# Optimization experiments

Hardware: AMD Instinct MI355X
Metric: run time of the kernel (lower is better)

The kernel has to match this reference:

```python
"""Hybrid bidirectional encoder trunk (DEPTH layers) applied to two request batches with shared weights.

Inputs:
  x_prompt (BATCH, SEQ, D_MODEL), x_sample (DEC_BATCH, DEC_SEQ, D_MODEL), plus per-layer stacked weights.
Outputs:
  (y_prompt (BATCH, SEQ, D_MODEL), y_sample (DEC_BATCH, DEC_SEQ, D_MODEL)).

Per layer (sandwich RMSNorm around every sub-layer):
  x += 0.5 * post(SwiGLU_1(pre(x)))                      # macaron half-step FFN
  x += post(Mix(pre(x)))                                 # parallel gated token mixers
  x += 0.5 * post(SwiGLU_2(pre(x)))                      # macaron half-step FFN
Mix(u): one combined input projection -> [A: GQA + qk-RMSNorm + 2-D axial rotary,
  B: 2-D neighbourhood attention with relative-position bias, C: bidirectional chunked GLA,
  per-branch sigmoid gates]; each branch projected to D_MODEL, gated sum, one output projection.
"""
import jax, jax.numpy as jnp
from jax import lax
import numpy as np

D_MODEL = 2048
BATCH = 16
SEQ = 2048
DEPTH = 4
DEC_BATCH = 8
DEC_SEQ = 2048

GRID_W = 64
HEAD_DIM = 128
A_Q = D_MODEL // 2
A_HEADS = A_Q // HEAD_DIM
A_KV_HEADS = A_HEADS // 4
A_GROUP = A_HEADS // A_KV_HEADS
A_KV = A_KV_HEADS * HEAD_DIM
ROPE_THETA = 10000.0
Q_BLOCK = 128
B_W = D_MODEL // 4
B_HEADS = B_W // HEAD_DIM
NA_ROWS = 8
NA_COLS = 16
C_V = D_MODEL // 4
C_HEADS = 4
C_DV = C_V // C_HEADS
C_DK = C_DV // 2
C_K = C_HEADS * C_DK
C_RANK = 16
C_TAU = 16.0
C_CHUNK = 64
D_FF = 5632
EPS = 1e-6
N_BRANCH = 3

SPLITS = (A_Q, A_KV, A_KV,
          B_W, B_W, B_W,
          C_K, C_K, C_V, C_V,
          C_RANK, C_RANK,
          D_MODEL, D_MODEL, D_MODEL)
N_IN = sum(SPLITS)
SPLIT_IDX = tuple(int(i) for i in np.cumsum(SPLITS)[:-1])


def rms_norm(x, gain):
    x32 = x.astype(jnp.float32)
    y = x32 * lax.rsqrt(jnp.mean(x32 * x32, axis=-1, keepdims=True) + EPS)
    return (y * gain.astype(jnp.float32)).astype(x.dtype)


def swiglu(x, w_in, w_out):
    g, u = jnp.split(x @ w_in, 2, axis=-1)
    return (jax.nn.silu(g) * u) @ w_out


def axial_rope(n_tok):
    t = jnp.arange(n_tok)
    pos_r = (t // GRID_W).astype(jnp.float32)
    pos_c = (t % GRID_W).astype(jnp.float32)
    half = HEAD_DIM // 2
    inv = ROPE_THETA ** (-jnp.arange(0, half, 2, dtype=jnp.float32) / half)
    ang = jnp.concatenate([pos_r[:, None] * inv, pos_c[:, None] * inv], axis=-1)
    return jnp.cos(ang), jnp.sin(ang)


def apply_rope(x, cos, sin):
    xp = x.astype(jnp.float32).reshape(*x.shape[:-1], HEAD_DIM // 2, 2)
    x1, x2 = xp[..., 0], xp[..., 1]
    c = cos[None, :, None, :]
    s = sin[None, :, None, :]
    out = jnp.stack([x1 * c - x2 * s, x1 * s + x2 * c], axis=-1)
    return out.reshape(x.shape).astype(x.dtype)


def mixer_a(q, k, v, qk_gain, cos, sin):
    bsz, n_tok, _ = q.shape
    q = q.reshape(bsz, n_tok, A_HEADS, HEAD_DIM)
    k = k.reshape(bsz, n_tok, A_KV_HEADS, HEAD_DIM)
    v = v.reshape(bsz, n_tok, A_KV_HEADS, HEAD_DIM)
    q = apply_rope(rms_norm(q, qk_gain[0]), cos, sin)
    k = apply_rope(rms_norm(k, qk_gain[1]), cos, sin)
    n_blk = n_tok // Q_BLOCK
    qb_all = q.reshape(bsz, n_blk, Q_BLOCK, A_KV_HEADS, A_GROUP, HEAD_DIM).transpose(1, 0, 2, 3, 4, 5)
    scale = HEAD_DIM ** -0.5

    def block(qb):
        s = jnp.einsum('bqkgd,bskd->bkgqs', qb, k, preferred_element_type=jnp.float32) * scale
        p = jax.nn.softmax(s, axis=-1).astype(v.dtype)
        return jnp.einsum('bkgqs,bskd->bqkgd', p, v)

    o = lax.map(block, qb_all)
    return o.transpose(1, 0, 2, 3, 4, 5).reshape(bsz, n_tok, A_Q)


def mixer_b(q, k, v, rpb):
    bsz, n_tok, _ = q.shape
    rows = n_tok // GRID_W
    wr = min(NA_ROWS, rows)
    q = q.reshape(bsz, rows, GRID_W, B_HEADS, HEAD_DIM) * (HEAD_DIM ** -0.5)
    k = k.reshape(bsz, rows, GRID_W, B_HEADS, HEAD_DIM)
    v = v.reshape(bsz, rows, GRID_W, B_HEADS, HEAD_DIM)
    cols = jnp.arange(GRID_W)
    col_start = jnp.clip(cols - NA_COLS // 2, 0, GRID_W - NA_COLS)
    col_idx = col_start[:, None] + jnp.arange(NA_COLS)[None, :]
    dc = col_idx - cols[:, None] + (NA_COLS - 1)

    def row_block(r):
        rs = jnp.clip(r - wr // 2, 0, rows - wr)
        kb = lax.dynamic_slice_in_dim(k, rs, wr, axis=1)
        vb = lax.dynamic_slice_in_dim(v, rs, wr, axis=1)
        kw = kb[:, :, col_idx]
        vw = vb[:, :, col_idx]
        dr = rs + jnp.arange(wr) - r + (NA_ROWS - 1)
        bias = rpb[:, dr[:, None, None], dc[None, :, :]]
        qr = lax.dynamic_index_in_dim(q, r, axis=1, keepdims=False)
        s = jnp.einsum('bqhd,bwqjhd->bhqwj', qr, kw, preferred_element_type=jnp.float32)
        s = s + bias.transpose(0, 2, 1, 3)[None].astype(jnp.float32)
        p = jax.nn.softmax(s.reshape(bsz, B_HEADS, GRID_W, wr * NA_COLS), axis=-1)
        p = p.reshape(bsz, B_HEADS, GRID_W, wr, NA_COLS).astype(v.dtype)
        return jnp.einsum('bhqwj,bwqjhd->bqhd', p, vw)

    o = lax.map(row_block, jnp.arange(rows))
    return o.transpose(1, 0, 2, 3, 4).reshape(bsz, n_tok, B_W)


def gla_scan(q, k, v, g):
    bsz, n_tok, n_h, dk = q.shape
    dv = v.shape[-1]
    n_ch = n_tok // C_CHUNK

    def to_chunks(t):
        return t.reshape(bsz, n_ch, C_CHUNK, n_h, t.shape[-1]).transpose(1, 0, 3, 2, 4)

    mask = jnp.tril(jnp.ones((C_CHUNK, C_CHUNK), dtype=bool))

    def step(state, inp):
        qi, ki, vi, gi = inp
        b = jnp.cumsum(gi, axis=-2)
        diff = b[:, :, :, None, :] - b[:, :, None, :, :]
        decay = jnp.exp(jnp.where(mask[:, :, None], diff, -jnp.inf))
        attn = jnp.einsum('bhid,bhjd,bhijd->bhij', qi, ki, decay)
        o = jnp.einsum('bhij,bhjv->bhiv', attn, vi) + jnp.einsum('bhid,bhdv->bhiv', qi * jnp.exp(b), state)
        b_last = b[:, :, -1:, :]
        state = jnp.exp(b_last[:, :, 0, :, None]) * state + jnp.einsum('bhjd,bhjv->bhdv', ki * jnp.exp(b_last - b), vi)
        return state, o

    state0 = jnp.zeros((bsz, n_h, dk, dv), jnp.float32)
    _, o = lax.scan(step, state0, (to_chunks(q), to_chunks(k), to_chunks(v), to_chunks(g)))
    return o.transpose(1, 0, 3, 2, 4).reshape(bsz, n_tok, n_h, dv)


def mixer_c(xq, xk, xv, xog, lr_f, lr_b, w_decay, b_decay, onorm):
    bsz, n_tok, _ = xq.shape
    f32 = jnp.float32
    q = xq.astype(f32).reshape(bsz, n_tok, C_HEADS, C_DK) * (C_DK ** -0.5)
    k = xk.astype(f32).reshape(bsz, n_tok, C_HEADS, C_DK)
    v = xv.astype(f32).reshape(bsz, n_tok, C_HEADS, C_DV)

    def log_decay(lr, w2, b2):
        z = lr.astype(f32) @ w2.astype(f32) + b2.astype(f32)
        return (jax.nn.log_sigmoid(z) / C_TAU).reshape(bsz, n_tok, C_HEADS, C_DK)

    g_f = log_decay(lr_f, w_decay[0], b_decay[0])
    g_b = log_decay(lr_b, w_decay[1], b_decay[1])
    flip = lambda t: jnp.flip(t, axis=1)
    o_f = gla_scan(q, k, v, g_f)
    o_b = flip(gla_scan(flip(q), flip(k), flip(v), flip(g_b)))
    o = rms_norm(o_f + o_b, onorm).reshape(bsz, n_tok, C_V)
    o = o * jax.nn.silu(xog.astype(f32))
    return o.astype(xq.dtype)


def token_mixing(u, w_in, gate_bias, qk_norm_a, rpb_b, w_decay_c, b_decay_c, onorm_c,
                 w_br_a, w_br_b, w_br_c, w_out, cos, sin):
    proj = u @ w_in
    (aq, ak, av, bq, bk, bv, cq, ck, cv, cog, clf, clb, ga, gb, gc) = jnp.split(proj, SPLIT_IDX, axis=-1)
    ya = mixer_a(aq, ak, av, qk_norm_a, cos, sin) @ w_br_a
    yb = mixer_b(bq, bk, bv, rpb_b) @ w_br_b
    yc = mixer_c(cq, ck, cv, cog, clf, clb, w_decay_c, b_decay_c, onorm_c) @ w_br_c
    merged = (jax.nn.sigmoid(ga + gate_bias[0]) * ya
              + jax.nn.sigmoid(gb + gate_bias[1]) * yb
              + jax.nn.sigmoid(gc + gate_bias[2]) * yc)
    return merged @ w_out


def trunk(x, norm_gains, w_in, gate_bias, qk_norm_a, rpb_b, w_decay_c, b_decay_c, onorm_c,
          w_br_a, w_br_b, w_br_c, w_out, w_ffn1_in, w_ffn1_out, w_ffn2_in, w_ffn2_out):
    cos, sin = axial_rope(x.shape[1])
    for l in range(DEPTH):
        ng = norm_gains[l]
        x = x + 0.5 * rms_norm(swiglu(rms_norm(x, ng[0]), w_ffn1_in[l], w_ffn1_out[l]), ng[1])
        mix = token_mixing(rms_norm(x, ng[2]), w_in[l], gate_bias[l], qk_norm_a[l], rpb_b[l],
                           w_decay_c[l], b_decay_c[l], onorm_c[l], w_br_a[l], w_br_b[l], w_br_c[l],
                           w_out[l], cos, sin)
        x = x + rms_norm(mix, ng[3])
        x = x + 0.5 * rms_norm(swiglu(rms_norm(x, ng[4]), w_ffn2_in[l], w_ffn2_out[l]), ng[5])
    return x


def setup_inputs(seed: int = 0) -> dict:
    key = jax.random.key(seed)
    ks = jax.random.split(key, 20)
    f32 = jnp.float32

    def dense(k, shape, fan_in):
        return jax.random.normal(k, shape, f32) * (fan_in ** -0.5)

    return {
        "x_prompt": jax.random.normal(ks[0], (BATCH, SEQ, D_MODEL), f32),
        "x_sample": jax.random.normal(ks[1], (DEC_BATCH, DEC_SEQ, D_MODEL), f32),
        "norm_gains": 1.0 + 0.02 * jax.random.normal(ks[2], (DEPTH, 6, D_MODEL), f32),
        "w_in": dense(ks[3], (DEPTH, D_MODEL, N_IN), D_MODEL),
        "gate_bias": 0.02 * jax.random.normal(ks[4], (DEPTH, N_BRANCH, D_MODEL), f32),
        "qk_norm_a": 1.0 + 0.02 * jax.random.normal(ks[5], (DEPTH, 2, HEAD_DIM), f32),
        "rpb_b": 0.1 * jax.random.normal(ks[6], (DEPTH, B_HEADS, 2 * NA_ROWS - 1, 2 * NA_COLS - 1), f32),
        "w_decay_c": dense(ks[7], (DEPTH, 2, C_RANK, C_K), C_RANK),
        "b_decay_c": 0.1 * jax.random.normal(ks[8], (DEPTH, 2, C_K), f32),
        "onorm_c": 1.0 + 0.02 * jax.random.normal(ks[9], (DEPTH, C_DV), f32),
        "w_br_a": dense(ks[10], (DEPTH, A_Q, D_MODEL), A_Q),
        "w_br_b": dense(ks[11], (DEPTH, B_W, D_MODEL), B_W),
        "w_br_c": dense(ks[12], (DEPTH, C_V, D_MODEL), C_V),
        "w_out": dense(ks[13], (DEPTH, D_MODEL, D_MODEL), D_MODEL),
        "w_ffn1_in": dense(ks[14], (DEPTH, D_MODEL, 2 * D_FF), D_MODEL),
        "w_ffn1_out": dense(ks[15], (DEPTH, D_FF, D_MODEL), D_FF),
        "w_ffn2_in": dense(ks[16], (DEPTH, D_MODEL, 2 * D_FF), D_MODEL),
        "w_ffn2_out": dense(ks[17], (DEPTH, D_FF, D_MODEL), D_FF),
    }


def reference(x_prompt, x_sample, norm_gains, w_in, gate_bias, qk_norm_a, rpb_b, w_decay_c, b_decay_c,
              onorm_c, w_br_a, w_br_b, w_br_c, w_out, w_ffn1_in, w_ffn1_out, w_ffn2_in, w_ffn2_out):
    y_prompt = trunk(x_prompt, norm_gains, w_in, gate_bias, qk_norm_a, rpb_b, w_decay_c, b_decay_c, onorm_c,
                     w_br_a, w_br_b, w_br_c, w_out, w_ffn1_in, w_ffn1_out, w_ffn2_in, w_ffn2_out)
    y_sample = trunk(x_sample, norm_gains, w_in, gate_bias, qk_norm_a, rpb_b, w_decay_c, b_decay_c, onorm_c,
                     w_br_a, w_br_b, w_br_c, w_out, w_ffn1_in, w_ffn1_out, w_ffn2_in, w_ffn2_out)
    return (y_prompt, y_sample)
```

## Files before the change

### kernel.hip

```cpp
#include <hip/hip_runtime.h>
#include <cstdio>
#include <cstdint>
__device__ __forceinline__ void wg_sync() { __builtin_amdgcn_fence(__ATOMIC_RELEASE, "workgroup"); __builtin_amdgcn_s_barrier(); __builtin_amdgcn_fence(__ATOMIC_ACQUIRE, "workgroup"); }
#define __syncthreads() wg_sync()

#ifndef ONE_LAUNCH
#define ONE_LAUNCH 1
#endif
#ifndef WGM_FI
#define WGM_FI 4
#endif
#ifndef WGM_FO
#define WGM_FO 2
#endif
#ifndef WGM_M1
#define WGM_M1 4
#endif
#ifndef WGM_M45
#define WGM_M45 4
#endif
#ifndef ATT_DUP
#define ATT_DUP 0
#endif
#ifndef DUP_MASK
#define DUP_MASK 0u
#endif
#ifndef PHASE_MASK
#define PHASE_MASK 0xFFFFFFFFu
#endif

#define GAS __attribute__((address_space(1)))
#define LAS __attribute__((address_space(3)))
typedef unsigned short bf16_t;
typedef short bf16x8 __attribute__((ext_vector_type(8)));
typedef short s16x4 __attribute__((ext_vector_type(4)));
typedef float f32x4 __attribute__((ext_vector_type(4)));
typedef float f32x2 __attribute__((ext_vector_type(2)));
typedef float f32x16 __attribute__((ext_vector_type(16)));
typedef unsigned u32x4 __attribute__((ext_vector_type(4)));
typedef unsigned u32x2 __attribute__((ext_vector_type(2)));

constexpr int M = 49152;
constexpr int SEQ = 2048, NSEQ = 24;
constexpr int D = 2048, FF = 5632, DEPTH = 4;
constexpr int NPROJ = 4608;
constexpr int NGATE = 6144;
constexpr int NIN = 10784, NIN_PAD = 11008;
constexpr int C_AQ = 0, C_AK = 1024, C_AV = 1280, C_BQ = 1536, C_BK = 2048, C_BV = 2560, C_CQ = 3072, C_CK = 3328, C_CV = 3584, C_OG = 4096;
constexpr int C_OC = 3072;
constexpr float EPS = 1e-6f;

constexpr size_t MiB = 1u << 20;
constexpr size_t WS_CTL = 0, CTL_BYTES = 1 * MiB;
constexpr size_t WS_WIN = 2 * MiB;
constexpr size_t WS_WF1I = 45 * MiB;
constexpr size_t WS_WF1O = 89 * MiB;
constexpr size_t WS_WF2I = 111 * MiB;
constexpr size_t WS_WF2O = 155 * MiB;
constexpr size_t WS_WBRA = 177 * MiB;
constexpr size_t WS_WBRB = 181 * MiB;
constexpr size_t WS_WBRC = 183 * MiB;
constexpr size_t WS_WOUT = 185 * MiB;
constexpr size_t WS_XN = 193 * MiB;
constexpr size_t WS_BIG = 385 * MiB;
constexpr size_t WS_PROJ = WS_BIG;
constexpr size_t WS_GATES = WS_BIG + 432 * MiB;
constexpr size_t WS_LR = WS_BIG + 1008 * MiB;
constexpr size_t WS_H = WS_BIG;
constexpr size_t WS_Y = WS_BIG + 528 * MiB;
constexpr size_t WS_OFB = WS_BIG + 1014 * MiB;
constexpr size_t WS_MG = WS_OFB + 48 * MiB;
constexpr size_t WS_RSTD = WS_MG + 192 * MiB;
constexpr size_t WS_OA = WS_RSTD + 1 * MiB;
constexpr int LDOM = 2048, OM_B = 1024, OM_C = 1536;
constexpr size_t WS_END = WS_OA + 192 * MiB;
constexpr int CW_Q = 32768;
static_assert(WS_Y + (size_t)M * D * 4 <= WS_LR, "Y inside GATES region");
constexpr int CW_BAR = 4096;
constexpr int CW_KRDY = 49152;
constexpr size_t ROPE_OFF = 524288;

__device__ __forceinline__ unsigned cvt_pk_bf16(float lo, float hi) { unsigned r; asm volatile("v_cvt_pk_bf16_f32 %0, %1, %2" : "=v"(r) : "v"(lo), "v"(hi)); return r; }
__device__ __forceinline__ float bflo(unsigned w) { return __uint_as_float(w << 16); }
__device__ __forceinline__ float bfhi(unsigned w) { return __uint_as_float(w & 0xffff0000u); }
__device__ __forceinline__ float bf2f(bf16_t v) { return __uint_as_float(((unsigned)v) << 16); }
__device__ __forceinline__ bf16_t f2bf(float f) { unsigned u = __float_as_uint(f); return (bf16_t)((u + 0x7fffu + ((u >> 16) & 1u)) >> 16); }
template <int CTRL> __device__ __forceinline__ float dpp_f(float v) { return __int_as_float(__builtin_amdgcn_update_dpp(0, __float_as_int(v), CTRL, 0xF, 0xF, true)); }
__device__ __forceinline__ float wave_sum(float v) {
    v += dpp_f<0xB1>(v); v += dpp_f<0x4E>(v); v += dpp_f<0x141>(v); v += dpp_f<0x140>(v);
    const int b = __float_as_int(v);
    return (__int_as_float(__builtin_amdgcn_readlane(b, 0)) + __int_as_float(__builtin_amdgcn_readlane(b, 16))) + (__int_as_float(__builtin_amdgcn_readlane(b, 32)) + __int_as_float(__builtin_amdgcn_readlane(b, 48)));
}
__device__ __forceinline__ float wave_max(float v) {
#pragma unroll
    for (int o = 1; o < 64; o <<= 1) v = fmaxf(v, __shfl_xor(v, o));
    return v;
}
__device__ __forceinline__ int opaque_tid() { int t = threadIdx.x; asm volatile("" : "+v"(t)); return t; }
__device__ __forceinline__ unsigned char* opq(unsigned char* p) { asm volatile("" : "+s"(p)); return p; }
__device__ __forceinline__ const float* lds_ptr(volatile LAS unsigned long long* tab, int i) { const unsigned long long v = tab[i];
    const unsigned lo = __builtin_amdgcn_readfirstlane((unsigned)v), hi = __builtin_amdgcn_readfirstlane((unsigned)(v >> 32)); return (const float*)(((unsigned long long)hi << 32) | lo); }
#define LDS_WAIT() asm volatile("s_waitcnt lgkmcnt(0)" ::: "memory")
#define VM_WAIT() asm volatile("s_waitcnt vmcnt(0)" ::: "memory")

namespace pg8 {
constexpr int BM = 256, BK = 64, HALF = 128, HTB = HALF * BK * 2, STAGE_BYTES = 8 * HTB, NXCD = 8;
__host__ __device__ __forceinline__ int lds_byte(int r, int c) { const int st = (r >> 4) * 2 + (c >> 5), rr = r & 15, cc = c & 31, ob = rr * 64 + cc * 2; return st * 1024 + (ob ^ (((ob >> 9) & 1) << 5)); }
__host__ __device__ __forceinline__ void stage_rc(int b, int& R, int& C) { const int st = b / 1024, sb = b % 1024, swz = sb ^ (((sb >> 9) & 1) << 5); R = (st >> 1) * 16 + swz / 64; C = (st & 1) * 32 + (swz % 64) / 2; }
__host__ __device__ __forceinline__ int perm32(int rho) { const int n = rho >> 4, i = rho & 15; return 8 * (i >> 2) + 4 * n + (i & 3); }

struct Unit { int pm, pn; };
struct Gemm { const bf16_t* A; const bf16_t* Bt; int M, N, K, lda; };

struct StaticOrder {
    int nM, nN, nwg, G, c, WGM;
    __host__ __device__ __forceinline__ void init(int M_, int N_, int G_, int c_, int wgm_ = 4) { nM = M_ / BM; nN = N_ / BM; nwg = nM * nN; G = G_; c = c_; WGM = wgm_; }
    __host__ __device__ bool next(int i, Unit& u) const {
        const long L = (long)i * G + c; if (L >= nwg) return false;
        int wgid = (int)L; { const int q = nwg / NXCD, r = nwg % NXCD, xcd = wgid % NXCD, off = wgid / NXCD; wgid = (xcd < r ? xcd * (q + 1) : r * (q + 1) + (xcd - r) * q) + off; }
        const int nig = WGM * nN, gid = wgid / nig, fm = gid * WGM, gsz = (nM - fm) < WGM ? (nM - fm) : WGM;
        u.pm = fm + ((wgid % nig) % gsz); u.pn = (wgid % nig) / gsz; return true;
    }
    __device__ __forceinline__ void a_ready(const Unit&) const {}
    __device__ __forceinline__ void done(const Unit&) const {}
};

struct EpiF32 {
    static constexpr bool PERM = false, AFTER_DRAIN = false, HAS_MID = false, USES_RSTD = false;
    float* C; int ldc;
    __device__ __forceinline__ void operator()(const f32x4 (&acc)[2][2][4][2], const Unit& u, int wr, int wc, int fr, int fq, const LAS float* rsl) const {
        const int row0 = u.pm * BM + wr * 64 + fr, col0 = u.pn * BM + wc * 32 + 4 * fq;
#pragma unroll
        for (int ai = 0; ai < 2; ++ai)
#pragma unroll
            for (int m = 0; m < 4; ++m) { float* rowp = C + (size_t)(row0 + ai * HALF + m * 16) * ldc + col0;
#pragma unroll
                for (int bj = 0; bj < 2; ++bj)
#pragma unroll
                    for (int n = 0; n < 2; ++n) *(f32x4*)(rowp + bj * HALF + n * 16) = acc[ai][bj][m][n]; }
    }
};
struct EpiBf16Plain {
    static constexpr bool PERM = true, AFTER_DRAIN = false, HAS_MID = false, USES_RSTD = false;
    bf16_t* C; int ldc;
    __device__ __forceinline__ void operator()(const f32x4 (&acc)[2][2][4][2], const Unit& u, int wr, int wc, int fr, int fq, const LAS float* rsl) const {
        const int row0 = u.pm * BM + wr * 64 + fr, col0 = u.pn * BM + wc * 32 + 8 * fq;
#pragma unroll
        for (int ai = 0; ai < 2; ++ai)
#pragma unroll
            for (int m = 0; m < 4; ++m) { bf16_t* p = C + (size_t)(row0 + ai * HALF + m * 16) * ldc + col0;
#pragma unroll
                for (int bj = 0; bj < 2; ++bj) { const f32x4 v0 = acc[ai][bj][m][0], v1 = acc[ai][bj][m][1];
                    u32x4 w; w.x = cvt_pk_bf16(v0[0], v0[1]); w.y = cvt_pk_bf16(v0[2], v0[3]); w.z = cvt_pk_bf16(v1[0], v1[1]); w.w = cvt_pk_bf16(v1[2], v1[3]);
                    *(u32x4*)(p + bj * HALF) = w; } }
    }
};
__device__ __forceinline__ float silu_f(float g) { return g * __builtin_amdgcn_rcpf(1.0f + __builtin_amdgcn_exp2f(-1.4426950408889634f * g)); }
__device__ __forceinline__ float sigmoid_f(float g) { return __builtin_amdgcn_rcpf(1.0f + __builtin_amdgcn_exp2f(-1.4426950408889634f * g)); }
__device__ __forceinline__ float swiglu1(float a, float b, float nrs, float irs2) { const float e = __builtin_amdgcn_exp2f(a * nrs); return (a * b) * __builtin_amdgcn_rcpf(__builtin_fmaf(e, irs2, irs2)); }
struct EpiSwiGLU {
    static constexpr bool PERM = true, AFTER_DRAIN = false, HAS_MID = false, USES_RSTD = true;
    bf16_t* H; const float* rstd;
    __device__ __forceinline__ void operator()(const f32x4 (&acc)[2][2][4][2], const Unit& u, int wr, int wc, int fr, int fq, const LAS float* rsl) const {
        const int row0 = u.pm * BM + wr * 64 + fr, col0 = u.pn * HALF + wc * 32 + 8 * fq;
#pragma unroll
        for (int ai = 0; ai < 2; ++ai)
#pragma unroll
            for (int m = 0; m < 4; ++m) { bf16_t* p = H + (size_t)(row0 + ai * HALF + m * 16) * FF + col0; const float rs = rsl[wr * 64 + fr + ai * HALF + m * 16];
                const float nrs = -1.4426950408889634f * rs, irs2 = __builtin_amdgcn_rcpf(rs * rs);
                const f32x4 a0 = acc[ai][0][m][0], a1 = acc[ai][0][m][1], b0 = acc[ai][1][m][0], b1 = acc[ai][1][m][1];
                float e[8], pr[8];
#pragma unroll
                for (int i = 0; i < 4; ++i) { e[i] = a0[i] * nrs; e[4 + i] = a1[i] * nrs; }
#pragma unroll
                for (int i = 0; i < 8; ++i) e[i] = __builtin_amdgcn_exp2f(e[i]);
#pragma unroll
                for (int i = 0; i < 4; ++i) { pr[i] = a0[i] * b0[i]; pr[4 + i] = a1[i] * b1[i]; }
#pragma unroll
                for (int i = 0; i < 8; ++i) e[i] = __builtin_fmaf(e[i], irs2, irs2);
#pragma unroll
                for (int i = 0; i < 8; ++i) e[i] = __builtin_amdgcn_rcpf(e[i]);
#pragma unroll
                for (int i = 0; i < 8; ++i) pr[i] *= e[i];
                u32x4 w; w.x = cvt_pk_bf16(pr[0], pr[1]); w.y = cvt_pk_bf16(pr[2], pr[3]); w.z = cvt_pk_bf16(pr[4], pr[5]); w.w = cvt_pk_bf16(pr[6], pr[7]);
                *(u32x4*)p = w; }
    }
};
__device__ __forceinline__ float gate_k(float a, float nrs, float nb) { const float e = __builtin_amdgcn_exp2f(__builtin_fmaf(a, nrs, nb));
    return fmaxf(__builtin_rintf(__builtin_amdgcn_rcpf(__builtin_fmaf(e, 1.0f / 255.0f, 1.0f / 255.0f))), 1.0f); }
__device__ __forceinline__ unsigned gate_q4(const f32x4 a, float nrs, const f32x4 nb) { unsigned w = __builtin_amdgcn_cvt_pk_u8_f32(gate_k(a[0], nrs, nb[0]), 0u, 0u); w = __builtin_amdgcn_cvt_pk_u8_f32(gate_k(a[1], nrs, nb[1]), 1u, w);
    w = __builtin_amdgcn_cvt_pk_u8_f32(gate_k(a[2], nrs, nb[2]), 2u, w); return __builtin_amdgcn_cvt_pk_u8_f32(gate_k(a[3], nrs, nb[3]), 3u, w); }
__device__ __forceinline__ f32x4 ub4(unsigned w) { return (f32x4){(float)(w & 0xffu), (float)((w >> 8) & 0xffu), (float)((w >> 16) & 0xffu), (float)(w >> 24)}; }
__device__ __forceinline__ f32x4 rcp4(const f32x4 v) { return (f32x4){__builtin_amdgcn_rcpf(v[0]), __builtin_amdgcn_rcpf(v[1]), __builtin_amdgcn_rcpf(v[2]), __builtin_amdgcn_rcpf(v[3])}; }
struct EpiProj {
    static constexpr bool PERM = true, AFTER_DRAIN = false, HAS_MID = false, USES_RSTD = true;
    bf16_t* PROJ; u32x4* GQ; float* LR; const float* gbias; const float* rstd;
    __device__ __forceinline__ void operator()(const f32x4 (&acc)[2][2][4][2], const Unit& u, int wr, int wc, int fr, int fq, const LAS float* rsl) const {
        const int row0 = u.pm * BM + wr * 64 + fr;
        if (u.pn < 18) {
            const int col0 = u.pn * BM + wc * 32 + 8 * fq;
#pragma unroll
            for (int ai = 0; ai < 2; ++ai)
#pragma unroll
                for (int m = 0; m < 4; ++m) { bf16_t* p = PROJ + (size_t)(row0 + ai * HALF + m * 16) * NPROJ + col0; const float rs = rsl[wr * 64 + fr + ai * HALF + m * 16];
#pragma unroll
                    for (int bj = 0; bj < 2; ++bj) { const f32x4 v0 = acc[ai][bj][m][0] * rs, v1 = acc[ai][bj][m][1] * rs;
                        u32x4 w; w.x = cvt_pk_bf16(v0[0], v0[1]); w.y = cvt_pk_bf16(v0[2], v0[3]); w.z = cvt_pk_bf16(v1[0], v1[1]); w.w = cvt_pk_bf16(v1[2], v1[3]);
                        *(u32x4*)(p + bj * HALF) = w; } }
        } else if (u.pn < 42) {
            const int gt = u.pn - 18, col0 = gt * BM + wc * 32 + 8 * fq;
            constexpr float NL2E = -1.4426950408889634f;
            const f32x4 b00 = *(const f32x4*)(gbias + col0) * NL2E, b01 = *(const f32x4*)(gbias + col0 + 4) * NL2E, b10 = *(const f32x4*)(gbias + col0 + HALF) * NL2E, b11 = *(const f32x4*)(gbias + col0 + HALF + 4) * NL2E;
            u32x4* gq = GQ + ((size_t)((gt >> 3) * (M / BM) + u.pm) * 8 + (gt & 7)) * 4096 + (wr * 4 + wc) * 512 + (fq * 16 + fr);
#pragma unroll
            for (int ai = 0; ai < 2; ++ai)
#pragma unroll
                for (int m = 0; m < 4; ++m) { const float nrs = NL2E * rsl[wr * 64 + fr + ai * HALF + m * 16];
                    float k[16];
#pragma unroll
                    for (int i = 0; i < 4; ++i) { k[i] = __builtin_fmaf(acc[ai][0][m][0][i], nrs, b00[i]); k[4 + i] = __builtin_fmaf(acc[ai][0][m][1][i], nrs, b01[i]);
                        k[8 + i] = __builtin_fmaf(acc[ai][1][m][0][i], nrs, b10[i]); k[12 + i] = __builtin_fmaf(acc[ai][1][m][1][i], nrs, b11[i]); }
#pragma unroll
                    for (int i = 0; i < 16; ++i) k[i] = __builtin_amdgcn_exp2f(k[i]);
#pragma unroll
                    for (int i = 0; i < 16; ++i) k[i] = __builtin_fmaf(k[i], 1.0f / 255.0f, 1.0f / 255.0f);
#pragma unroll
                    for (int i = 0; i < 16; ++i) k[i] = __builtin_amdgcn_rcpf(k[i]);
#pragma unroll
                    for (int i = 0; i < 16; ++i) k[i] = fmaxf(__builtin_rintf(k[i]), 1.0f);
                    u32x4 w;
                    w.x = __builtin_amdgcn_cvt_pk_u8_f32(k[3], 3u, __builtin_amdgcn_cvt_pk_u8_f32(k[2], 2u, __builtin_amdgcn_cvt_pk_u8_f32(k[1], 1u, __builtin_amdgcn_cvt_pk_u8_f32(k[0], 0u, 0u))));
                    w.y = __builtin_amdgcn_cvt_pk_u8_f32(k[7], 3u, __builtin_amdgcn_cvt_pk_u8_f32(k[6], 2u, __builtin_amdgcn_cvt_pk_u8_f32(k[5], 1u, __builtin_amdgcn_cvt_pk_u8_f32(k[4], 0u, 0u))));
                    w.z = __builtin_amdgcn_cvt_pk_u8_f32(k[11], 3u, __builtin_amdgcn_cvt_pk_u8_f32(k[10], 2u, __builtin_amdgcn_cvt_pk_u8_f32(k[9], 1u, __builtin_amdgcn_cvt_pk_u8_f32(k[8], 0u, 0u))));
                    w.w = __builtin_amdgcn_cvt_pk_u8_f32(k[15], 3u, __builtin_amdgcn_cvt_pk_u8_f32(k[14], 2u, __builtin_amdgcn_cvt_pk_u8_f32(k[13], 1u, __builtin_amdgcn_cvt_pk_u8_f32(k[12], 0u, 0u))));
                    gq[(ai * 4 + m) * 64] = w; }
        } else {
            if (wc == 0) {
#pragma unroll
                for (int ai = 0; ai < 2; ++ai)
#pragma unroll
                    for (int m = 0; m < 4; ++m) { float* p = LR + (size_t)(row0 + ai * HALF + m * 16) * 32 + 8 * fq; const float rs = rsl[wr * 64 + fr + ai * HALF + m * 16];
                        *(f32x4*)p = acc[ai][0][m][0] * rs; *(f32x4*)(p + 4) = acc[ai][0][m][1] * rs; }
            }
        }
    }
};
struct EpiMerge3 {
    static constexpr bool PERM = true, AFTER_DRAIN = false, HAS_MID = true, USES_RSTD = false;
    static constexpr int MID0 = 1024 / BK, MID1 = 1536 / BK;
    static constexpr size_t GSTRIDE = (size_t)(M / BM) * 8 * 4096;
    const u32x4* GQ; bf16_t* MG;
    __device__ __forceinline__ void mid(f32x4 (&acc)[2][2][4][2], const Unit& u, int seg, int wr, int wc, int fr, int fq) const {
        const u32x4* gp = GQ + (size_t)seg * GSTRIDE + ((size_t)u.pm * 8 + u.pn) * 4096 + (wr * 4 + wc) * 512 + (fq * 16 + fr);
        u32x4 gn[8], gd[8];
#pragma unroll
        for (int j = 0; j < 8; ++j) { gn[j] = gp[j * 64]; gd[j] = gp[GSTRIDE + j * 64]; }
#pragma unroll
        for (int j = 0; j < 8; ++j) { const int ai = j >> 2, m = j & 3;
            acc[ai][0][m][0] = acc[ai][0][m][0] * (ub4(gn[j].x) * rcp4(ub4(gd[j].x))); acc[ai][0][m][1] = acc[ai][0][m][1] * (ub4(gn[j].y) * rcp4(ub4(gd[j].y)));
            acc[ai][1][m][0] = acc[ai][1][m][0] * (ub4(gn[j].z) * rcp4(ub4(gd[j].z))); acc[ai][1][m][1] = acc[ai][1][m][1] * (ub4(gn[j].w) * rcp4(ub4(gd[j].w))); }
    }
    __device__ __forceinline__ void operator()(const f32x4 (&acc)[2][2][4][2], const Unit& u, int wr, int wc, int fr, int fq, const LAS float* rsl) const {
        const int row0 = u.pm * BM + wr * 64 + fr, col0 = u.pn * BM + wc * 32 + 8 * fq;
        const u32x4* gp = GQ + 2 * GSTRIDE + ((size_t)u.pm * 8 + u.pn) * 4096 + (wr * 4 + wc) * 512 + (fq * 16 + fr);
        u32x4 gc[8];
#pragma unroll
        for (int j = 0; j < 8; ++j) gc[j] = gp[j * 64];
        constexpr float S = 1.0f / 255.0f;
#pragma unroll
        for (int j = 0; j < 8; ++j) { const int ai = j >> 2, m = j & 3; bf16_t* p = MG + (size_t)(row0 + ai * HALF + m * 16) * D + col0;
            const f32x4 v0 = acc[ai][0][m][0] * (ub4(gc[j].x) * S), v1 = acc[ai][0][m][1] * (ub4(gc[j].y) * S), v2 = acc[ai][1][m][0] * (ub4(gc[j].z) * S), v3 = acc[ai][1][m][1] * (ub4(gc[j].w) * S);
            u32x4 w; w.x = cvt_pk_bf16(v0[0], v0[1]); w.y = cvt_pk_bf16(v0[2], v0[3]); w.z = cvt_pk_bf16(v1[0], v1[1]); w.w = cvt_pk_bf16(v1[2], v1[3]); *(u32x4*)p = w;
            w.x = cvt_pk_bf16(v2[0], v2[1]); w.y = cvt_pk_bf16(v2[2], v2[3]); w.z = cvt_pk_bf16(v3[0], v3[1]); w.w = cvt_pk_bf16(v3[2], v3[3]); *(u32x4*)(p + HALF) = w; }
    }
};
// ... 670 lines not shown
        if (cc + 1 < 32) GLA_LOAD(cc + 1);
        const size_t mi = m0 + 16 * ib + li; f32x4 oo[4]; float ss = 0.f;
        {
            bf16x8 qF[2];
#pragma unroll
            for (int ks = 0; ks < 2; ++ks) qF[ks] = *(const LAS bf16x8*)(lds + O_Q + (16 * ib + li) * P64 + (32 * ks + 8 * g) * 2);
            f32x4 P[4];
#pragma unroll
            for (int jb = 0; jb < 4; ++jb) {
                f32x4 a = {0.f, 0.f, 0.f, 0.f};
                const bool need = dir ? (jb >= ib) : (jb <= ib);
                if (need) {
#pragma unroll
                    for (int ks = 0; ks < 2; ++ks) a = __builtin_amdgcn_mfma_f32_16x16x32_bf16(*(const LAS bf16x8*)(lds + O_K + (16 * jb + li) * P64 + (32 * ks + 8 * g) * 2), qF[ks], a, 0, 0, 0); }
#pragma unroll
                for (int r = 0; r < 4; ++r) { const int jl = 4 * g + r;
                    const bool keep = (jb == ib) ? (dir ? (jl >= li) : (jl <= li)) : need;
                    P[jb][r] = keep ? a[r] : 0.f; }
            }
            bf16x8 pfr[2];
#pragma unroll
            for (int s = 0; s < 2; ++s) { const float t[8] = {P[2 * s][0], P[2 * s][1], P[2 * s][2], P[2 * s][3], P[2 * s + 1][0], P[2 * s + 1][1], P[2 * s + 1][2], P[2 * s + 1][3]}; pfr[s] = pack8(t); }
            s16x4 vl[4][2], vhh[4][2], kl[2], kh2[2];
            {
                const unsigned vbase = lbase + O_V + (unsigned)((4 * g + (li >> 2)) * PV + (64 * vh + 4 * (li & 3)) * 2);
                const unsigned kbase = lbase + O_KH + (unsigned)((4 * g + (li >> 2)) * P64 + (16 * ib + 4 * (li & 3)) * 2);
                asm volatile("ds_read_b64_tr_b16 %0, %20 offset:0\n\t"
                         "ds_read_b64_tr_b16 %1, %20 offset:4352\n\t"
                         "ds_read_b64_tr_b16 %2, %20 offset:8704\n\t"
                         "ds_read_b64_tr_b16 %3, %20 offset:13056\n\t"
                         "ds_read_b64_tr_b16 %4, %20 offset:32\n\t"
                         "ds_read_b64_tr_b16 %5, %20 offset:4384\n\t"
                         "ds_read_b64_tr_b16 %6, %20 offset:8736\n\t"
                         "ds_read_b64_tr_b16 %7, %20 offset:13088\n\t"
                         "ds_read_b64_tr_b16 %8, %20 offset:64\n\t"
                         "ds_read_b64_tr_b16 %9, %20 offset:4416\n\t"
                         "ds_read_b64_tr_b16 %10, %20 offset:8768\n\t"
                         "ds_read_b64_tr_b16 %11, %20 offset:13120\n\t"
                         "ds_read_b64_tr_b16 %12, %20 offset:96\n\t"
                         "ds_read_b64_tr_b16 %13, %20 offset:4448\n\t"
                         "ds_read_b64_tr_b16 %14, %20 offset:8800\n\t"
                         "ds_read_b64_tr_b16 %15, %20 offset:13152\n\t"
                         "ds_read_b64_tr_b16 %16, %21 offset:0\n\t"
                         "ds_read_b64_tr_b16 %17, %21 offset:2304\n\t"
                         "ds_read_b64_tr_b16 %18, %21 offset:4608\n\t"
                         "ds_read_b64_tr_b16 %19, %21 offset:6912\n\t"
                         "s_waitcnt lgkmcnt(0)"
                         : "=&v"(vl[0][0]), "=&v"(vhh[0][0]), "=&v"(vl[0][1]), "=&v"(vhh[0][1]), "=&v"(vl[1][0]), "=&v"(vhh[1][0]), "=&v"(vl[1][1]), "=&v"(vhh[1][1]), "=&v"(vl[2][0]), "=&v"(vhh[2][0]), "=&v"(vl[2][1]), "=&v"(vhh[2][1]), "=&v"(vl[3][0]), "=&v"(vhh[3][0]), "=&v"(vl[3][1]), "=&v"(vhh[3][1]), "=&v"(kl[0]), "=&v"(kh2[0]), "=&v"(kl[1]), "=&v"(kh2[1])
                         : "v"(vbase), "v"(kbase) : "memory");
            }
            bf16x8 sfr[4][2];
#pragma unroll
            for (int vt = 0; vt < 4; ++vt)
#pragma unroll
                for (int ks = 0; ks < 2; ++ks) sfr[vt][ks] = *(const LAS bf16x8*)(lds + O_S + (64 * vh + 16 * vt + li) * P64 + (32 * ks + 8 * g) * 2);
            const float dec = *(const LAS float*)(lds + O_DEC + 4 * (16 * ib + li));
            __builtin_amdgcn_sched_barrier(0);
#pragma unroll
            for (int vt = 0; vt < 4; ++vt) {
                const int v0 = 64 * vh + 16 * vt;
                f32x4 o = {0.f, 0.f, 0.f, 0.f};
#pragma unroll
                for (int s = 0; s < 2; ++s) o = __builtin_amdgcn_mfma_f32_16x16x32_bf16(TR_JOIN(vl[vt][s], vhh[vt][s]), pfr[s], o, 0, 0, 0);
#pragma unroll
                for (int ks = 0; ks < 2; ++ks) o = __builtin_amdgcn_mfma_f32_16x16x32_bf16(sfr[vt][ks], qF[ks], o, 0, 0, 0);
                if (dir == 0) { u32x2 ov; ov.x = (unsigned)f2bf(o.x) | ((unsigned)f2bf(o.y) << 16); ov.y = (unsigned)f2bf(o.z) | ((unsigned)f2bf(o.w) << 16);
                    *(u32x2*)(OFB + mi * 512 + h * 128 + v0 + 4 * g) = ov; }
                else { const u32x2 f = ofr[vt];
                    o.x += bflo(f.x); o.y += bfhi(f.x); o.z += bflo(f.y); o.w += bfhi(f.y); oo[vt] = o; ss += (o.x * o.x + o.y * o.y) + (o.z * o.z + o.w * o.w); }
                f32x4 sn = S[vt] * dec;
#pragma unroll
                for (int s = 0; s < 2; ++s) sn = __builtin_amdgcn_mfma_f32_16x16x32_bf16(TR_JOIN(vl[vt][s], vhh[vt][s]), TR_JOIN(kl[s], kh2[s]), sn, 0, 0, 0);
                S[vt] = sn;
            }
        }
        if (dir) { ss += __shfl_xor(ss, 16); ss += __shfl_xor(ss, 32); if (g == 0) red[vh * 64 + 16 * ib + li] = ss; }
        __syncthreads();
        if (dir) {
            const float rstd = 1.0f / sqrtf((red[16 * ib + li] + red[64 + 16 * ib + li]) * (1.0f / 128.0f) + EPS);
#pragma unroll
            for (int vt = 0; vt < 4; ++vt) { const int v0 = 64 * vh + 16 * vt;
                const u32x2 og = ogr[vt]; const f32x4 gn = *(const LAS f32x4*)(gns + v0 + 4 * g);
                u32x2 ov; ov.x = cvt_pk_bf16(oo[vt].x * rstd * gn.x * pg8::silu_f(bflo(og.x)), oo[vt].y * rstd * gn.y * pg8::silu_f(bfhi(og.x)));
                ov.y = cvt_pk_bf16(oo[vt].z * rstd * gn.z * pg8::silu_f(bflo(og.y)), oo[vt].w * rstd * gn.w * pg8::silu_f(bfhi(og.y)));
                *(u32x2*)(OC + mi * LDOM + h * 128 + v0 + 4 * g) = ov; }
            if (cc + 1 < 32) GLA_LOAD_O(cc + 1);
        }
#pragma unroll
        for (int vt = 0; vt < 4; ++vt)
#pragma unroll
            for (int r = 0; r < 4; ++r) *(LAS bf16_t*)(lds + O_S + (64 * vh + 16 * vt + 4 * g + r) * P64 + (16 * ib + li) * 2) = f2bf(S[vt][r]);
    }
    __syncthreads();
  }
#undef GLA_LOAD
#undef GLA_LOAD_O
}
constexpr int NPH = 15;
enum { P_F1A = 0, P_F1B, P_N1, P_M1, P_PREP, P_ATT, P_NA, P_GLA, P_GLC, P_M4, P_M5, P_N2, P_F2A, P_F2B, P_N3 };
constexpr int NGP = 1 + DEPTH * NPH;
struct Args { const float* in[18]; float* out; unsigned char* ws; int gp_lo, gp_hi; };

typedef decltype(__builtin_amdgcn_kernarg_segment_ptr()) kargp_t;
__device__ __forceinline__ unsigned long long karg_q(int byte_off) { kargp_t p_ = __builtin_amdgcn_kernarg_segment_ptr(); asm volatile("" : "+s"(p_));
    return *(const unsigned long long __attribute__((address_space(4)))*)((const char __attribute__((address_space(4)))*)p_ + byte_off); }
__global__ void __launch_bounds__(512, 2) __attribute__((target("no-packed-fp32-ops"))) fwd(Args args) {
    extern __shared__ __attribute__((aligned(16))) unsigned char lds_raw[];
    LAS unsigned char* const lds0 = (LAS unsigned char*)lds_raw;
    const int G0 = gridDim.x, wg0 = blockIdx.x;
#define PENV LAS unsigned char* lds = lds0; int G = G0, wg = wg0; asm volatile("" : "+s"(lds), "+s"(G), "+s"(wg)); const int NGW = G * 8; (void)NGW; (void)lds; (void)wg
    volatile LAS unsigned* MISC = (volatile LAS unsigned*)(lds0 + MISC_OFF);
    volatile LAS unsigned long long* PT = (volatile LAS unsigned long long*)(lds0 + PTAB_OFF);
    { const int t0 = threadIdx.x;
      for (int u = t0; u < (LDS_BYTES - LDSCTL_OFF) / 4; u += 512) ((LAS unsigned*)(lds0 + LDSCTL_OFF))[u] = 0u;
      __syncthreads();
      __syncthreads(); }
#if ONE_LAUNCH
    constexpr int lo = 0, hi = NGP;
#else
    const int lo = args.gp_lo, hi = args.gp_hi;
#endif
    XcdBarrier bar; bar.bar = (unsigned*)(args.ws + WS_CTL) + CW_BAR; bar.x = 0; bar.st = nullptr;
    if (hi - lo > 1) bar = xcd_barrier_setup((unsigned*)(args.ws + WS_CTL) + CW_BAR, MISC + 8);
#define SEAM(gp) do { if ((gp) + 1 < hi) xcd_barrier(bar); } while (0)
#define INP(i) ((const float*)(const GAS float*)karg_q(8 * (i)))
#define WSP() ((unsigned char*)(GAS unsigned char*)karg_q(8 * 19))
#define XP() ((float*)(GAS float*)karg_q(8 * 18))
#define TIDS() PENV; const int tid = opaque_tid(), lane = tid & 63, wave = __builtin_amdgcn_readfirstlane(tid >> 6), gw = wg * 8 + wave; (void)tid; (void)lane; (void)wave; (void)gw

    if (((PHASE_MASK >> 31) & 1u) && lo <= 0 && 0 < hi) {
        TIDS(); unsigned char* ws = WSP(); bf16_t* XB = (bf16_t*)(ws + WS_XN); float* RSTD = (float*)(ws + WS_RSTD);
        LayerW w; w.w_in = INP(3); w.w_bra = INP(10); w.w_brb = INP(11); w.w_brc = INP(12); w.w_out = INP(13); w.f1i = INP(14); w.f1o = INP(15); w.f2i = INP(16); w.f2o = INP(17); w.ng = INP(2);
        if (wg == 0) { f32x2* cs = (f32x2*)(ws + WS_CTL + ROPE_OFF);
            for (int i = tid; i < 2048; i += 512) { const int pos = i >> 5, mi = i & 31; const float inv = powf(10000.0f, -(float)mi / 32.0f); float s, c; sincosf((float)pos * inv, &s, &c); cs[i] = (f32x2){c, s}; } }
        phase_weights(w, ws, lds, gw, NGW, wave, lane);
        const float* xp = INP(0); const float* xs = INP(1);
        for (int m = gw; m < M; m += NGW) {
            const float* src = m < 16 * SEQ ? xp + (size_t)m * D : xs + (size_t)(m - 16 * SEQ) * D;
            const f32x4* xr = (const f32x4*)src + lane; f32x4 x[8]; float s = 0.f;
#pragma unroll
            for (int j = 0; j < 8; ++j) { x[j] = xr[64 * j]; s += (x[j].x * x[j].x + x[j].y * x[j].y) + (x[j].z * x[j].z + x[j].w * x[j].w); }
            u32x2* o8 = (u32x2*)(XB + (size_t)m * D) + lane;
#pragma unroll
            for (int j = 0; j < 8; ++j) { u32x2 wv; wv.x = cvt_pk_bf16(x[j].x, x[j].y); wv.y = cvt_pk_bf16(x[j].z, x[j].w); o8[64 * j] = wv; }
            const float rstd = 1.0f / sqrtf(wave_sum(s) * (1.0f / D) + EPS);
            if (lane == 0) RSTD[m] = rstd;
        }
        SEAM(0);
    }
    for (int l = 0; l < DEPTH; ++l) {
        const int gp0 = 1 + l * NPH;
        if (gp0 + NPH <= lo || gp0 >= hi) continue;
#define IN(p) (((PHASE_MASK >> (p)) & 1u) && lo <= gp0 + (p) && gp0 + (p) < hi)
#define FFN_PAIR(ff, pa, pb) do { \
        if (IN(pa)) { PENV; unsigned char* ws = WSP(); pg8::Gemm g{(const bf16_t*)(ws + WS_XN), (const bf16_t*)(ws + ((ff) ? WS_WF2I : WS_WF1I)), M, 2 * FF, D, D}; pg8::StaticOrder S; S.init(M, 2 * FF, G, wg, WGM_FI); \
            pg8::EpiSwiGLU E{(bf16_t*)(ws + WS_H), (const float*)(ws + WS_RSTD)}; pg8::gemm_phase<pg8::EpiSwiGLU, pg8::StaticOrder, true, true>(lds, g, S, E); if ((DUP_MASK >> (pa)) & 1u) pg8::gemm_phase<pg8::EpiSwiGLU, pg8::StaticOrder, true, true>(lds, g, S, E); SEAM(gp0 + (pa)); } \
        if (IN(pb)) { PENV; unsigned char* ws = WSP(); pg8::Gemm g{(const bf16_t*)(ws + WS_H), (const bf16_t*)(ws + ((ff) ? WS_WF2O : WS_WF1O)), M, D, FF, FF}; pg8::StaticOrder S; S.init(M, D, G, wg, WGM_FO); \
            pg8::EpiBf16Plain E{(bf16_t*)(ws + WS_Y), D}; pg8::gemm_phase<pg8::EpiBf16Plain, pg8::StaticOrder, true, true>(lds, g, S, E); if ((DUP_MASK >> (pb)) & 1u) pg8::gemm_phase<pg8::EpiBf16Plain, pg8::StaticOrder, true, true>(lds, g, S, E); SEAM(gp0 + (pb)); } } while (0)
#define NORM_PHASE(p, ipost, coef, last) do { if (IN(p)) { TIDS(); unsigned char* ws = WSP(); const float* ng = INP(2) + (size_t)l * 6 * D; \
            phase_norm((bf16_t*)(ws + WS_XN), (const bf16_t*)(ws + WS_Y), (float*)(ws + WS_RSTD), (last) ? XP() : nullptr, ng + (ipost) * D, (coef), gw, NGW, lane);

        FFN_PAIR(0, P_F1A, P_F1B);
        NORM_PHASE(P_N1, 1, 0.5f, false) SEAM(gp0 + P_N1); } } while (0);
        if (IN(P_M1)) { PENV;
            unsigned char* ws = WSP();
            pg8::Gemm g{(const bf16_t*)(ws + WS_XN), (const bf16_t*)(ws + WS_WIN), M, NIN_PAD, D, D}; pg8::StaticOrder S; S.init(M, NIN_PAD, G, wg, WGM_M1);
            pg8::EpiProj E{(bf16_t*)(ws + WS_PROJ), (u32x4*)(ws + WS_GATES), (float*)(ws + WS_LR), INP(4) + (size_t)l * 3 * D, (const float*)(ws + WS_RSTD)};
            pg8::gemm_phase<pg8::EpiProj, pg8::StaticOrder, true, true>(lds, g, S, E);
            if ((DUP_MASK >> P_M1) & 1u) pg8::gemm_phase<pg8::EpiProj, pg8::StaticOrder, true, true>(lds, g, S, E);
            SEAM(gp0 + P_M1);
        }
        if (IN(P_ATT)) { PENV;
            unsigned char* ws = WSP(); bf16_t* PROJ = (bf16_t*)(ws + WS_PROJ);
            {
                const int tid_k = opaque_tid(), lane_k = tid_k & 63, gw_k = wg * 8 + __builtin_amdgcn_readfirstlane(tid_k >> 6);
                prep_k(PROJ, INP(5) + (size_t)l * 256, (const f32x2*)(ws + WS_CTL + ROPE_OFF), gw_k, G * 8, lane_k);
                asm volatile("s_waitcnt vmcnt(0)" ::: "memory"); __syncthreads();
                if (threadIdx.x == 0) { __builtin_amdgcn_fence(__ATOMIC_RELEASE, "agent"); asm volatile("s_waitcnt vmcnt(0)" ::: "memory");
                    __hip_atomic_fetch_add((unsigned*)(ws + WS_CTL) + CW_KRDY + 64 * l, 1u, __ATOMIC_RELAXED, __HIP_MEMORY_SCOPE_AGENT); }
            }
            bool k_ready = false;
            const int ngrp = (G % 8 == 0) ? 8 : 1, xg = wg % ngrp, slot = wg / ngrp, per = G / ngrp;
            for (int gu = slot; gu < 96 / ngrp; gu += per) { const int U = xg * (96 / ngrp) + gu;
                gla_seq_unit(PROJ, (const float*)(ws + WS_LR), INP(7) + (size_t)l * 2 * 16 * 256, INP(8) + (size_t)l * 512, (bf16_t*)(ws + WS_OFB), (bf16_t*)(ws + WS_OA) + OM_C, INP(9) + (size_t)l * 128, lds, U >> 2, U & 3); }
            na_load_bias(INP(6) + (size_t)l * 4 * 15 * 31, lds);
            unsigned* head = (unsigned*)(ws + WS_CTL) + CW_Q + (l * 8 + xg) * 64;
            const int n_att = 1536 / ngrp, n_na = (3072 / NAR) / ngrp;
            LAS unsigned* qslot = (LAS unsigned*)(lds + MISC_OFF + 64);
            for (;;) {
                __syncthreads();
                if (threadIdx.x == 0) *qslot = __hip_atomic_fetch_add(head, 1u, __ATOMIC_RELAXED, __HIP_MEMORY_SCOPE_AGENT);
                __syncthreads();
                const int idx = __builtin_amdgcn_readfirstlane((int)*(volatile LAS unsigned*)qslot);
                if (idx >= n_att * (1 + ATT_DUP) + n_na) break;
                if (idx < n_att * (1 + ATT_DUP)) { const int idx0 = idx; const int idx = idx0 % n_att;
                    const int rnd = idx >> 5, mem = idx & 31, grp = (ngrp == 8) ? rnd * 8 + xg : rnd;
                    const int b = grp >> 1, kvh = grp & 1, h = kvh * 4 + (mem >> 3), qb = mem & 7;
                    const size_t rowq = (size_t)b * SEQ + qb * 256, rowk = (size_t)b * SEQ;
                    bf16_t* Qp = PROJ + rowq * NPROJ + C_AQ + h * 128;
                    if (!k_ready) {
                        if (threadIdx.x == 0) { unsigned* kc = (unsigned*)(ws + WS_CTL) + CW_KRDY + 64 * l; unsigned sp = 0u;
                            while (__hip_atomic_load(kc, __ATOMIC_RELAXED, __HIP_MEMORY_SCOPE_AGENT) < (unsigned)G && ++sp < XB_SPIN_CAP) __builtin_amdgcn_s_sleep(1);
                            __builtin_amdgcn_fence(__ATOMIC_ACQUIRE, "agent"); asm volatile("s_waitcnt vmcnt(0)" ::: "memory"); }
                        __syncthreads(); k_ready = true; }
                    att::attn_dense_body(Qp, PROJ + rowk * NPROJ + C_AK + kvh * 128, PROJ + rowk * NPROJ + C_AV + kvh * 128, (bf16_t*)(ws + WS_OA) + rowq * LDOM + h * 128, SEQ, (char*)lds_raw + 49152, INP(5) + (size_t)l * 256, (const f32x2*)(ws + WS_CTL + ROPE_OFF), qb * 256);
                } else {
                    na_unit(PROJ, (bf16_t*)(ws + WS_OA) + OM_B, lds, xg * n_na + (idx - n_att * (1 + ATT_DUP)));
                }
            }
            SEAM(gp0 + P_GLA);
        }
        if (IN(P_M4)) { PENV;
            unsigned char* ws = WSP();
            pg8::Gemm g{(const bf16_t*)(ws + WS_OA), (const bf16_t*)(ws + WS_WBRA), M, D, LDOM, LDOM}; pg8::StaticOrder S; S.init(M, D, G, wg, WGM_M45);
            pg8::EpiMerge3 E{(const u32x4*)(ws + WS_GATES), (bf16_t*)(ws + WS_MG)};
            pg8::gemm_phase<pg8::EpiMerge3, pg8::StaticOrder, true, true>(lds, g, S, E);
            if ((DUP_MASK >> P_M4) & 1u) pg8::gemm_phase<pg8::EpiMerge3, pg8::StaticOrder, true, true>(lds, g, S, E);
            SEAM(gp0 + P_M4);
        }
        if (IN(P_M5)) { PENV;
            unsigned char* ws = WSP();
            pg8::Gemm g{(const bf16_t*)(ws + WS_MG), (const bf16_t*)(ws + WS_WOUT), M, D, D, D}; pg8::StaticOrder S; S.init(M, D, G, wg, WGM_M45);
            pg8::EpiBf16Plain E{(bf16_t*)(ws + WS_Y), D};
            pg8::gemm_phase<pg8::EpiBf16Plain, pg8::StaticOrder, true, true>(lds, g, S, E);
            if ((DUP_MASK >> P_M5) & 1u) pg8::gemm_phase<pg8::EpiBf16Plain, pg8::StaticOrder, true, true>(lds, g, S, E);
            SEAM(gp0 + P_M5);
        }
        NORM_PHASE(P_N2, 3, 1.0f, false) SEAM(gp0 + P_N2); } } while (0);
        FFN_PAIR(1, P_F2A, P_F2B);
        NORM_PHASE(P_N3, 5, 0.5f, (l + 1 == DEPTH))
            if (l + 1 < DEPTH) { LayerW w; w.w_in = INP(3) + (size_t)(l + 1) * D * NIN; w.w_bra = INP(10) + (size_t)(l + 1) * 1024 * D; w.w_brb = INP(11) + (size_t)(l + 1) * 512 * D; w.w_brc = INP(12) + (size_t)(l + 1) * 512 * D;
                w.w_out = INP(13) + (size_t)(l + 1) * D * D; w.f1i = INP(14) + (size_t)(l + 1) * D * 2 * FF; w.f1o = INP(15) + (size_t)(l + 1) * FF * D; w.f2i = INP(16) + (size_t)(l + 1) * D * 2 * FF; w.f2o = INP(17) + (size_t)(l + 1) * FF * D; w.ng = INP(2) + (size_t)(l + 1) * 6 * D;
                phase_weights(w, ws, lds, gw, NGW, wave, lane); if ((DUP_MASK >> 20) & 1u) phase_weights(w, ws, lds, gw, NGW, wave, lane); }
            SEAM(gp0 + P_N3); } } while (0);
#undef FFN_PAIR
#undef NORM_PHASE
#undef IN
    }
#undef SEAM
}

extern "C" void kernel_launch(void* const* d_in, const int* in_sizes, int n_in, void* d_out, int out_size, void* d_ws, size_t ws_size, hipStream_t stream) {
    static int grid = 0;
    if (grid == 0) {
        if (n_in != 18 || out_size != M * D || ws_size < WS_END) { fprintf(stderr, "kernel_launch: unexpected shapes: n_in %d out %d ws %zu (need %zu)\n", n_in, out_size, ws_size, (size_t)WS_END); grid = -1; return; }
        int dev = 0, cus = 0, per_cu = 0;
        if (hipGetDevice(&dev) != hipSuccess || hipDeviceGetAttribute(&cus, hipDeviceAttributeMultiprocessorCount, dev) != hipSuccess) { grid = -1; return; }
        if (hipFuncSetAttribute((const void*)fwd, hipFuncAttributeMaxDynamicSharedMemorySize, LDS_BYTES) != hipSuccess) { fprintf(stderr, "kernel_launch: hipFuncSetAttribute failed\n"); grid = -1; return; }
        if (hipOccupancyMaxActiveBlocksPerMultiprocessor(&per_cu, (const void*)fwd, 512, LDS_BYTES) != hipSuccess || per_cu < 1) fprintf(stderr, "kernel_launch: occupancy query says %d\n", per_cu);
        (void)hipGetLastError();
        grid = cus;
    }
    if (grid < 0) return;
    (void)hipMemsetAsync((char*)d_ws + WS_CTL, 0, CTL_BYTES, stream);
    Args a{};
    for (int i = 0; i < 18; ++i) a.in[i] = (const float*)d_in[i];
    a.out = (float*)d_out; a.ws = (unsigned char*)d_ws;
#if ONE_LAUNCH
    a.gp_lo = 0; a.gp_hi = NGP;
    hipLaunchKernelGGL(fwd, dim3(grid), dim3(512), LDS_BYTES, stream, a);
#else
    for (int gp = 0; gp < NGP; ++gp) { a.gp_lo = gp; a.gp_hi = gp + 1; hipLaunchKernelGGL(fwd, dim3(grid), dim3(512), LDS_BYTES, stream, a); }
#endif
    const hipError_t le = hipPeekAtLastError();
    if (le != hipSuccess) fprintf(stderr, "kernel_launch: launch failed: %s\n", hipGetErrorName(le));
}
```

Measured before the change: 34.18 ms.

## Dynamically claim tail GEMM tiles from atomic pool in FFN-in and mix-in phases

Measured after the change: 33.85 ms. Within noise of the previous version (-1.0%).

```diff
diff --git a/kernel.hip b/kernel.hip
--- a/kernel.hip
+++ b/kernel.hip
@@ -77,6 +77,7 @@
 constexpr int CW_Q = 32768;
 static_assert(WS_Y + (size_t)M * D * 4 <= WS_LR, "Y inside GATES region");
 constexpr int CW_BAR = 4096;
+constexpr int CW_POOL = 57344;
 constexpr int CW_KRDY = 49152;
 constexpr size_t ROPE_OFF = 524288;
 
@@ -121,6 +122,17 @@
         const int nig = WGM * nN, gid = wgid / nig, fm = gid * WGM, gsz = (nM - fm) < WGM ? (nM - fm) : WGM;
         u.pm = fm + ((wgid % nig) % gsz); u.pn = (wgid % nig) / gsz; return true;
     }
+    __device__ __forceinline__ void a_ready(const Unit&) const {}
+    __device__ __forceinline__ void done(const Unit&) const {}
+};
+template <int ROUNDS> struct StaticOrderCut : StaticOrder {
+    __device__ __forceinline__ bool next(int i, Unit& u) const { if (i >= ROUNDS) return false; return StaticOrder::next(i, u); }
+    __device__ __forceinline__ int pool_size() const { const int n = nwg - ROUNDS * G; return n > 0 ? n : 0; }
+    __device__ __forceinline__ void pool_unit(int p, Unit& u) const { StaticOrder t = *this; t.c = p; t.next(ROUNDS, u); }
+};
+struct OneUnit {
+    Unit u;
+    __device__ __forceinline__ bool next(int i, Unit& o) const { if (i) return false; o = u; return true; }
     __device__ __forceinline__ void a_ready(const Unit&) const {}
     __device__ __forceinline__ void done(const Unit&) const {}
 };
@@ -1097,9 +1109,15 @@
         const int gp0 = 1 + l * NPH;
         if (gp0 + NPH <= lo || gp0 >= hi) continue;
 #define IN(p) (((PHASE_MASK >> (p)) & 1u) && lo <= gp0 + (p) && gp0 + (p) < hi)
+#define POOL_CLAIM_RUN(EPI) do { __syncthreads(); if (threadIdx.x == 0) *qs = __hip_atomic_fetch_add(head, 1u, __ATOMIC_RELAXED, __HIP_MEMORY_SCOPE_AGENT); __syncthreads(); \
+            const int pi_ = __builtin_amdgcn_readfirstlane((int)*(volatile LAS unsigned*)qs); \
+            if (pi_ < npool) { pg8::OneUnit S1; S.pool_unit(pi_, S1.u); pg8::gemm_phase<EPI, pg8::OneUnit, true, true>(lds, g, S1, E); } } while (0)
 #define FFN_PAIR(ff, pa, pb) do { \
-        if (IN(pa)) { PENV; unsigned char* ws = WSP(); pg8::Gemm g{(const bf16_t*)(ws + WS_XN), (const bf16_t*)(ws + ((ff) ? WS_WF2I : WS_WF1I)), M, 2 * FF, D, D}; pg8::StaticOrder S; S.init(M, 2 * FF, G, wg, WGM_FI); \
-            pg8::EpiSwiGLU E{(bf16_t*)(ws + WS_H), (const float*)(ws + WS_RSTD)}; pg8::gemm_phase<pg8::EpiSwiGLU, pg8::StaticOrder, true, true>(lds, g, S, E); if ((DUP_MASK >> (pa)) & 1u) pg8::gemm_phase<pg8::EpiSwiGLU, pg8::StaticOrder, true, true>(lds, g, S, E); SEAM(gp0 + (pa)); } \
+        if (IN(pa)) { PENV; unsigned char* ws = WSP(); pg8::Gemm g{(const bf16_t*)(ws + WS_XN), (const bf16_t*)(ws + ((ff) ? WS_WF2I : WS_WF1I)), M, 2 * FF, D, D}; pg8::StaticOrderCut<32> S; S.init(M, 2 * FF, G, wg, WGM_FI); \
+            pg8::EpiSwiGLU E{(bf16_t*)(ws + WS_H), (const float*)(ws + WS_RSTD)}; pg8::gemm_phase<pg8::EpiSwiGLU, pg8::StaticOrderCut<32>, true, true>(lds, g, S, E); \
+            { unsigned* head = (unsigned*)(ws + WS_CTL) + CW_POOL + 64 * (4 + l * 2 + (ff)); LAS unsigned* qs = (LAS unsigned*)(lds + MISC_OFF + 64); const int npool = S.pool_size(); \
+              POOL_CLAIM_RUN(pg8::EpiSwiGLU); POOL_CLAIM_RUN(pg8::EpiSwiGLU); } \
+            SEAM(gp0 + (pa)); } \
         if (IN(pb)) { PENV; unsigned char* ws = WSP(); pg8::Gemm g{(const bf16_t*)(ws + WS_H), (const bf16_t*)(ws + ((ff) ? WS_WF2O : WS_WF1O)), M, D, FF, FF}; pg8::StaticOrder S; S.init(M, D, G, wg, WGM_FO); \
             pg8::EpiBf16Plain E{(bf16_t*)(ws + WS_Y), D}; pg8::gemm_phase<pg8::EpiBf16Plain, pg8::StaticOrder, true, true>(lds, g, S, E); if ((DUP_MASK >> (pb)) & 1u) pg8::gemm_phase<pg8::EpiBf16Plain, pg8::StaticOrder, true, true>(lds, g, S, E); SEAM(gp0 + (pb)); } } while (0)
 #define NORM_PHASE(p, ipost, coef, last) do { if (IN(p)) { TIDS(); unsigned char* ws = WSP(); const float* ng = INP(2) + (size_t)l * 6 * D; \
@@ -1109,10 +1127,15 @@
         NORM_PHASE(P_N1, 1, 0.5f, false) SEAM(gp0 + P_N1); } } while (0);
         if (IN(P_M1)) { PENV;
             unsigned char* ws = WSP();
-            pg8::Gemm g{(const bf16_t*)(ws + WS_XN), (const bf16_t*)(ws + WS_WIN), M, NIN_PAD, D, D}; pg8::StaticOrder S; S.init(M, NIN_PAD, G, wg, WGM_M1);
+            pg8::Gemm g{(const bf16_t*)(ws + WS_XN), (const bf16_t*)(ws + WS_WIN), M, NIN_PAD, D, D}; pg8::StaticOrderCut<32> S; S.init(M, NIN_PAD, G, wg, WGM_M1);
             pg8::EpiProj E{(bf16_t*)(ws + WS_PROJ), (u32x4*)(ws + WS_GATES), (float*)(ws + WS_LR), INP(4) + (size_t)l * 3 * D, (const float*)(ws + WS_RSTD)};
-            pg8::gemm_phase<pg8::EpiProj, pg8::StaticOrder, true, true>(lds, g, S, E);
-            if ((DUP_MASK >> P_M1) & 1u) pg8::gemm_phase<pg8::EpiProj, pg8::StaticOrder, true, true>(lds, g, S, E);
+            pg8::gemm_phase<pg8::EpiProj, pg8::StaticOrderCut<32>, true, true>(lds, g, S, E);
+            {
+                unsigned* head = (unsigned*)(ws + WS_CTL) + CW_POOL + 64 * l; LAS unsigned* qs = (LAS unsigned*)(lds + MISC_OFF + 64);
+                __syncthreads(); if (threadIdx.x == 0) *qs = __hip_atomic_fetch_add(head, 1u, __ATOMIC_RELAXED, __HIP_MEMORY_SCOPE_AGENT); __syncthreads();
+                const int pi = __builtin_amdgcn_readfirstlane((int)*(volatile LAS unsigned*)qs);
+                if (pi < S.pool_size()) { pg8::OneUnit S1; S.pool_unit(pi, S1.u); pg8::gemm_phase<pg8::EpiProj, pg8::OneUnit, true, true>(lds, g, S1, E); }
+            }
             SEAM(gp0 + P_M1);
         }
         if (IN(P_ATT)) { PENV;
```
